# Performance work log

Measured on AMD Instinct MI355X. Metric: run time of the kernel, lower is better.

The kernel has to match this reference:

```python
import math
import jax, jax.numpy as jnp
from jax import lax
import numpy as np

D_MODEL = 1024
BATCH = 16
SEQ = 2048
DEPTH = 4

PLE_DIM = 256
D_FF = 2816
RMS_EPS = 1e-6
N_BRANCH = 3
MIX_W = 512

HG_HEADS = 8
HG_DK = 64
HG_DV = 64
HG_CHUNK = 64
NSA_HEADS = 8
NSA_KV_HEADS = 2
NSA_HD = 64
CMP_LEN = 32
CMP_STRIDE = 16
CMP_HIDDEN = 128
SLC_BLOCK = 64
SLC_TOPN = 8
SLC_QBLOCK = 64
WIN = 256
WIN_QBLOCK = 128
RW_HEADS = 8
RW_HD = 64
RW_DECAY_LORA = 64
RW_A_LORA = 64
RW_GATE_LORA = 128
RW_GN_EPS = 64e-5
REL_BUCKETS = 32
REL_MAX_DIST = 128

HG_W = HG_HEADS * HG_DK
NSA_W = NSA_HEADS * NSA_HD
NSA_KV_W = NSA_KV_HEADS * NSA_HD
RW_W = RW_HEADS * RW_HD
RW_SIZES = (RW_W, RW_W, RW_W, RW_DECAY_LORA, RW_A_LORA, RW_GATE_LORA)
RW_COLS = 3 * RW_W + RW_DECAY_LORA + RW_A_LORA + RW_GATE_LORA
IN_SIZES = (HG_W, HG_W, HG_W, HG_W, NSA_W, NSA_KV_W, NSA_KV_W, NSA_KV_W, NSA_KV_W, NSA_KV_W, NSA_KV_W, 3 * NSA_HEADS, RW_COLS, N_BRANCH * D_MODEL)
IN_COLS = 4 * HG_W + NSA_W + 6 * NSA_KV_W + 3 * NSA_HEADS + RW_COLS + N_BRANCH * D_MODEL


def _split(t, sizes):
    return jnp.split(t, np.cumsum(sizes)[:-1].tolist(), axis=-1)


def rmsnorm(x, g, eps=RMS_EPS):
    xf = x.astype(jnp.float32)
    y = xf * lax.rsqrt(jnp.mean(xf * xf, axis=-1, keepdims=True) + eps)
    return (y * g.astype(jnp.float32)).astype(x.dtype)


def swiglu(x, w_gu, w_d):
    gate, up = jnp.split(x @ w_gu, 2, axis=-1)
    return (jax.nn.silu(gate) * up) @ w_d


def t5_bucket(n):
    n = jnp.maximum(n, 0)
    max_exact = REL_BUCKETS // 2
    nf = jnp.maximum(n, 1).astype(jnp.float32)
    large = max_exact + (jnp.log(nf / max_exact) / math.log(REL_MAX_DIST / max_exact) * (REL_BUCKETS - max_exact)).astype(jnp.int32)
    large = jnp.minimum(large, REL_BUCKETS - 1)
    return jnp.where(n < max_exact, n, large)


def masked_softmax(logits, mask):
    logits = jnp.where(mask, logits.astype(jnp.float32), -jnp.inf)
    m = jnp.max(logits, axis=-1, keepdims=True)
    m = jnp.where(jnp.isfinite(m), m, 0.0)
    e = jnp.exp(logits - m)
    return e / jnp.maximum(jnp.sum(e, axis=-1, keepdims=True), 1e-30)


def hgrn2(q_raw, f_raw, i_raw, g_raw, lb, norm_g):
    B, S, _ = q_raw.shape
    H, C = HG_HEADS, HG_CHUNK
    N = S // C
    f32 = jnp.float32
    z = f_raw.astype(f32)
    lb = jnp.maximum(lb, 0.0)
    log_f = jnp.logaddexp(jax.nn.log_sigmoid(z), jnp.log(lb) + jax.nn.log_sigmoid(-z))
    k = (1.0 - lb) * jax.nn.sigmoid(-z)
    q = jax.nn.silu(q_raw.astype(f32))
    v = i_raw.astype(f32)

    def chunks(t, d):
        return t.reshape(B, N, C, H, d).transpose(1, 0, 3, 2, 4)

    causal = jnp.tril(jnp.ones((C, C), dtype=bool))[:, :, None]

    def step(state, inp):
        qc, kc, vc, lfc = inp
        b = jnp.cumsum(lfc, axis=2)
        decay = jnp.exp(jnp.where(causal, b[:, :, :, None, :] - b[:, :, None, :, :], -jnp.inf))
        scores = jnp.sum(qc[:, :, :, None, :] * kc[:, :, None, :, :] * decay, axis=-1)
        o = scores @ vc + jnp.einsum("bhtd,bhde->bhte", qc * jnp.exp(b), state)
        b_end = b[:, :, -1:, :]
        state = jnp.exp(b_end[:, :, 0, :, None]) * state + jnp.einsum("bhsd,bhse->bhde", kc * jnp.exp(b_end - b), vc)
        return state, o

    state0 = jnp.zeros((B, H, HG_DK, HG_DV), f32)
    _, o = lax.scan(step, state0, (chunks(q, HG_DK), chunks(k, HG_DK), chunks(v, HG_DV), chunks(log_f, HG_DK)))
    o = o.transpose(1, 0, 3, 2, 4).reshape(B, S, H, HG_DV)
    o = o * lax.rsqrt(jnp.mean(o * o, axis=-1, keepdims=True) + RMS_EPS) * norm_g.astype(f32).reshape(H, HG_DV)
    o = o.reshape(B, S, H * HG_DV) * jax.nn.silu(g_raw.astype(f32))
    return o.astype(q_raw.dtype)


def nsa(q_raw, k_cmp, v_cmp, k_slc, v_slc, k_win, v_win, gate_raw, pe, w1, w2, rel_bias):
    B, S, _ = q_raw.shape
    G, HPG, Dh = NSA_KV_HEADS, NSA_HEADS // NSA_KV_HEADS, NSA_HD
    q = q_raw.reshape(B, S, G, HPG, Dh) * (Dh ** -0.5)
    kv = lambda t: t.reshape(B, S, G, Dh)
    pos = jnp.arange(S)

    n_cmp = (S - CMP_LEN) // CMP_STRIDE + 1
    blk_idx = np.arange(n_cmp)[:, None] * CMP_STRIDE + np.arange(CMP_LEN)[None, :]

    def compress(t, pe_, w1_, w2_):
        blocks = t[:, blk_idx] + pe_[None, None, :, None, :]
        hid = jax.nn.silu(jnp.einsum("bnlgd,ldh->bngh", blocks, w1_.reshape(CMP_LEN, Dh, CMP_HIDDEN)))
        return hid @ w2_

    kc = compress(kv(k_cmp), pe[0], w1[0], w2[0])
    vc = compress(kv(v_cmp), pe[1], w1[1], w2[1])
    dist_c = pos[:, None] - jnp.asarray(blk_idx[:, -1])[None, :]
    bias_c = rel_bias[t5_bucket(dist_c)].reshape(S, n_cmp, G, HPG).transpose(2, 3, 0, 1)
    p_cmp = masked_softmax(jnp.einsum("bsghd,bngd->bghsn", q, kc) + bias_c, dist_c >= 0)
    o_cmp = jnp.einsum("bghsn,bngd->bsghd", p_cmp, vc.astype(jnp.float32))

    n_slc = S // SLC_BLOCK
    s_lo = np.arange(n_slc) * SLC_BLOCK
    cover = ((blk_idx[:, :1] <= (s_lo + SLC_BLOCK - 1)[None, :]) & (blk_idx[:, -1:] >= s_lo[None, :])).astype(np.float32)
    imp = jnp.einsum("bghsn,nm->bgsm", p_cmp, jnp.asarray(cover))
    cur = (pos // SLC_BLOCK)[:, None]
    blk = jnp.arange(n_slc)[None, :]
    forced = (blk == 0) | (blk == cur) | (blk == cur - 1)
    score = jnp.where(forced, jnp.inf, jnp.where(blk <= cur, imp, -jnp.inf))
    n_sel = min(SLC_TOPN, n_slc)
    _, sel = lax.top_k(score, n_sel)

    ks = kv(k_slc).reshape(B, n_slc, SLC_BLOCK, G, Dh).transpose(0, 3, 1, 2, 4)
    vs = kv(v_slc).reshape(B, n_slc, SLC_BLOCK, G, Dh).transpose(0, 3, 1, 2, 4)
    n_qb = S // SLC_QBLOCK
    q_b = q.reshape(B, n_qb, SLC_QBLOCK, G, HPG, Dh).transpose(1, 0, 2, 3, 4, 5)
    sel_b = sel.reshape(B, G, n_qb, SLC_QBLOCK, n_sel).transpose(2, 0, 1, 3, 4)
    qpos_b = pos.reshape(n_qb, SLC_QBLOCK)
    bi = jnp.arange(B)[:, None, None, None]
    gi = jnp.arange(G)[None, :, None, None]
    table_g = rel_bias.reshape(REL_BUCKETS, G, HPG).transpose(1, 0, 2)
    n_keys = n_sel * SLC_BLOCK

    def slc_block(args):
        qb, sb, qp = args
        kg = ks[bi, gi, sb].reshape(B, G, SLC_QBLOCK, n_keys, Dh)
        vg = vs[bi, gi, sb].reshape(B, G, SLC_QBLOCK, n_keys, Dh)
        kpos = (sb[..., None] * SLC_BLOCK + jnp.arange(SLC_BLOCK)).reshape(B, G, SLC_QBLOCK, n_keys)
        dist = qp[None, None, :, None] - kpos
        bias = table_g[gi, t5_bucket(dist)].transpose(0, 1, 4, 2, 3)
        logits = jnp.einsum("bqghd,bgqkd->bghqk", qb, kg) + bias
        pr = masked_softmax(logits, (dist >= 0)[:, :, None])
        return jnp.einsum("bghqk,bgqkd->bqghd", pr, vg.astype(jnp.float32))

    o_slc = lax.map(slc_block, (q_b, sel_b, qpos_b)).transpose(1, 0, 2, 3, 4, 5).reshape(B, S, G, HPG, Dh)

    nwb = S // WIN_QBLOCK
    nprev = WIN // WIN_QBLOCK
    kw_len = (nprev + 1) * WIN_QBLOCK

    def band(t):
        tb = jnp.pad(t.reshape(B, nwb, WIN_QBLOCK, G, Dh), ((0, 0), (nprev, 0), (0, 0), (0, 0), (0, 0)))
        return jnp.concatenate([tb[:, j:j + nwb] for j in range(nprev + 1)], axis=2)

    kwb, vwb = band(kv(k_win)), band(kv(v_win))
    ka = np.arange(kw_len)
    rel = nprev * WIN_QBLOCK + np.arange(WIN_QBLOCK)[:, None] - ka[None, :]
    kpos_w = (np.arange(nwb)[:, None] - nprev) * WIN_QBLOCK + ka[None, :]
    mask_w = ((rel >= 0) & (rel < WIN))[None] & (kpos_w >= 0)[:, None, :]
    bias_w = rel_bias[t5_bucket(jnp.asarray(rel))].reshape(WIN_QBLOCK, kw_len, G, HPG).transpose(2, 3, 0, 1)
    qw = q.reshape(B, nwb, WIN_QBLOCK, G, HPG, Dh)
    pw = masked_softmax(jnp.einsum("bnqghd,bnkgd->bnghqk", qw, kwb) + bias_w, jnp.asarray(mask_w)[None, :, None, None])
    o_win = jnp.einsum("bnghqk,bnkgd->bnqghd", pw, vwb.astype(jnp.float32)).reshape(B, S, G, HPG, Dh)

    g = jax.nn.sigmoid(gate_raw.astype(jnp.float32)).reshape(B, S, G, HPG, 3)
    o = g[..., 0:1] * o_cmp + g[..., 1:2] * o_slc + g[..., 2:3] * o_win
    return o.reshape(B, S, NSA_W).astype(q_raw.dtype)


def rwkv7(proj, mu, w0, wB, a0, aB, gB, k_k, k_a, r_k, ln_w, ln_b):
    B, S, _ = proj.shape
    H, N = RW_HEADS, RW_HD
    f32 = jnp.float32
    prev = jnp.pad(proj, ((0, 0), (1, 0), (0, 0)))[:, :-1]
    xm = proj + (prev - proj) * mu
    r, k, v, wl, al, gl = _split(xm, RW_SIZES)
    w = -jax.nn.softplus(-(w0 + jnp.tanh(wl) @ wB)) - 0.5
    decay = jnp.exp(-jnp.exp(w.astype(f32)))
    a = jax.nn.sigmoid(a0 + al @ aB)
    g = jax.nn.sigmoid(gl) @ gB
    hd = lambda t: t.astype(f32).reshape(B, S, H, N)
    kk = hd(k * k_k)
    kk = kk / jnp.maximum(jnp.sqrt(jnp.sum(kk * kk, axis=-1, keepdims=True)), 1e-12)
    k = k * (1.0 + (a - 1.0) * k_a)
    r_h, k_h, v_h, a_h, w_h = hd(r), hd(k), hd(v), hd(a), hd(decay)
    tm = lambda t: t.transpose(1, 0, 2, 3)

    def step(st, inp):
        r_t, w_t, k_t, v_t, kk_t, a_t = inp
        sa = jnp.einsum("bhvk,bhk->bhv", st, -kk_t)
        st = st * w_t[:, :, None, :] + sa[..., None] * (kk_t * a_t)[:, :, None, :] + v_t[..., None] * k_t[:, :, None, :]
        return st, jnp.einsum("bhvk,bhk->bhv", st, r_t)

    st0 = jnp.zeros((B, H, N, N), f32)
    _, y = lax.scan(step, st0, (tm(r_h), tm(w_h), tm(k_h), tm(v_h), tm(kk), tm(a_h)))
    y = y.transpose(1, 0, 2, 3)
    mean = jnp.mean(y, axis=-1, keepdims=True)
    var = jnp.mean(jnp.square(y - mean), axis=-1, keepdims=True)
    y = (y - mean) * lax.rsqrt(var + RW_GN_EPS) * ln_w.astype(f32).reshape(H, N) + ln_b.astype(f32).reshape(H, N)
    y = y + jnp.sum(r_h * k_h * r_k.astype(f32), axis=-1, keepdims=True) * v_h
    return (y.reshape(B, S, H * N) * g.astype(f32)).astype(proj.dtype)


def setup_inputs(seed: int = 0) -> dict:
    key = jax.random.key(seed)
    keys = iter(jax.random.split(key, 40))
    f32 = jnp.float32
    L, D = DEPTH, D_MODEL

    def nrm(shape, scale):
        return jax.random.normal(next(keys), shape, f32) * scale

# ... rest of the reference not shown
```

## Files before the change

kernel.hip:

```cpp
#include <hip/hip_runtime.h>
#include <hip/hip_cooperative_groups.h>
#include <cstdio>
namespace cg = cooperative_groups;

#define LAS __attribute__((address_space(3)))
#define DI __device__ __forceinline__
typedef unsigned short bf16_t;
typedef short bf16x8 __attribute__((ext_vector_type(8)));
typedef float f32x4 __attribute__((ext_vector_type(4)));
typedef float f32x2 __attribute__((ext_vector_type(2)));
typedef float f32x16 __attribute__((ext_vector_type(16)));
typedef unsigned u32x4 __attribute__((ext_vector_type(4)));
typedef unsigned u32x2 __attribute__((ext_vector_type(2)));

constexpr int T_TOK = 32768, SEQ = 2048, NB = 16, DM = 1024, DFF = 2816, DEPTH = 4;
constexpr int PLD = 8448;
constexpr int C_HQ = 0, C_HF = 512, C_HI = 1024, C_HG = 1536, C_NQ = 2048, C_KC = 2560, C_VC = 2688, C_KS = 2816, C_VS = 2944,
              C_KW = 3072, C_VW = 3200, C_RW = 3328, C_MG = 5120, C_NG = 8192, N_WIN = 8192, IN_COLS = 8216;
enum { I_X = 0, I_P, I_F1N, I_F1GU, I_F1D, I_MIXN, I_WIN, I_HGLB, I_HGN, I_PE, I_CW1, I_CW2, I_RELB, I_MU, I_W0, I_WB, I_A0, I_AB, I_GB,
       I_KK, I_KA, I_RK, I_LNW, I_LNB, I_WBR, I_WOUT, I_F2N, I_F2GU, I_F2D, I_PLEN, I_PLEG, I_PLEW, I_FINN, N_INPUTS };

constexpr size_t WS_BAR = 0;
constexpr size_t WS_PEB = 16384;
constexpr size_t WS_WBF = 20480;
constexpr size_t E_GU1 = 0, E_D1 = E_GU1 + 5632ull * 1024, E_IN = E_D1 + 1024ull * 2816, E_BR = E_IN + 8448ull * 1024, E_OUT = E_BR + 3ull * 1024 * 512,
                 E_GU2 = E_GU1, E_D2 = E_D1  , E_PG = E_OUT + 1024ull * 1024, E_PW = E_PG + 1024ull * 1024,
                 E_C1 = E_PW + 1024ull * 256, E_LORA = E_C1 + 2ull * 256 * 1024, E_NG = E_LORA + 1536ull * 256, E_END = E_NG + 256ull * 1024;
constexpr size_t WS_UN = WS_WBF + E_END * 2;
constexpr size_t WS_ORW = WS_UN + (size_t)T_TOK * 1024 * 2;
constexpr size_t WS_XK = WS_ORW + (size_t)T_TOK * 512 * 2;
constexpr size_t WS_XV = WS_XK + 4096ull * 1024 * 2;
constexpr size_t WS_P01 = WS_XV + 4096ull * 1024 * 2;
constexpr size_t WS_KC = WS_P01 + 2ull * 4096 * 256 * 4;
constexpr size_t WS_LACT = WS_KC + 2ull * 16 * 2 * 128 * 64 * 4;
constexpr size_t WS_PROJ = WS_LACT + (size_t)T_TOK * 256 * 2;
constexpr size_t WS_END = WS_PROJ + (size_t)T_TOK * PLD * 2;
constexpr size_t WS_ACT = WS_PROJ;
constexpr size_t WS_PB = WS_PROJ + 200ull * 1024 * 1024;
constexpr size_t WS_TMP = WS_PROJ + 256ull * 1024 * 1024;
constexpr int LDS_BYTES = 144 * 1024;

struct Params {
    const float* in[N_INPUTS];
    float* out;
    unsigned char* ws;
    int ph_lo, ph_hi;
};
typedef const Params __attribute__((address_space(4)))* CP;

DI int tid_() { int t = threadIdx.x; asm volatile("" : "+v"(t)); return t; }
DI int bid_() { int b = blockIdx.x; asm volatile("" : "+s"(b)); return b; }
typedef __bf16 bf16v2 __attribute__((ext_vector_type(2)));
DI float bf2f(bf16_t b) { return __uint_as_float(((unsigned)b) << 16); }
DI unsigned pack2(float lo, float hi) { const f32x2 v = {lo, hi}; return __builtin_bit_cast(unsigned, __builtin_convertvector(v, bf16v2)); }
DI bf16_t f2bf(float f) { return (bf16_t)(pack2(f, 0.f) & 0xFFFFu); }
DI float sigmoidf_(float x) { return __builtin_amdgcn_rcpf(1.0f + __builtin_amdgcn_exp2f(-1.4426950408889634f * x)); }
DI float siluf_(float x) { return x * __builtin_amdgcn_rcpf(1.0f + __builtin_amdgcn_exp2f(-1.4426950408889634f * x)); }
DI float shfl_xor_(float v, int mask, int lane) { return __int_as_float(__builtin_amdgcn_ds_bpermute((lane ^ mask) << 2, __float_as_int(v))); }
DI float dppf_(float v, int) { return v; }
#define DPPF(v, ctrl) __int_as_float(__builtin_amdgcn_mov_dpp(__float_as_int(v), ctrl, 0xF, 0xF, true))
DI float wave_sum(float v) {
    v += DPPF(v, 0xB1); v += DPPF(v, 0x4E); v += DPPF(v, 0x141); v += DPPF(v, 0x140);
    const float s0 = __int_as_float(__builtin_amdgcn_readlane(__float_as_int(v), 0)), s1 = __int_as_float(__builtin_amdgcn_readlane(__float_as_int(v), 16));
    const float s2 = __int_as_float(__builtin_amdgcn_readlane(__float_as_int(v), 32)), s3 = __int_as_float(__builtin_amdgcn_readlane(__float_as_int(v), 48));
    return (s0 + s1) + (s2 + s3);
}

#define MFMA32(a, b, c) __builtin_amdgcn_mfma_f32_32x32x16_bf16((a), (b), (c), 0, 0, 0)
namespace pg8 {
constexpr int BM = 256, BK = 64, HALF = 128, HTB = HALF * BK * 2, STAGE_BYTES = 8 * HTB, NXCD = 8, WGM = 8;
DI int lds_byte(int r, int c) { const int st = (r >> 4) * 2 + (c >> 5), rr = r & 15, cc = c & 31, ob = rr * 64 + cc * 2; return st * 1024 + (ob ^ (((ob >> 9) & 1) << 5)); }
DI void stage_rc(int b, int& R, int& C) { const int st = b / 1024, sb = b % 1024, swz = sb ^ (((sb >> 9) & 1) << 5); R = (st >> 1) * 16 + swz / 64; C = (st & 1) * 32 + (swz % 64) / 2; }
DI int perm32(int rho) { const int n = rho >> 4, i = rho & 15; return 8 * (i >> 2) + 4 * n + (i & 3); }
struct Unit { int pm, pn; };
struct Gemm { const bf16_t* A; const bf16_t* Bt; int M, N, K, lda; };
struct StaticOrder {
    int nM, nN, nwg, G, c;
// ... 129 lines not shown
        EPI_LOOP_PERM({ f32x4 a = v0, b = v1;
            if (is_mg) { for (int j = 0; j < 4; ++j) { a[j] = sigmoidf_(a[j]); b[j] = sigmoidf_(b[j]); } }
            u32x4 w; w.x = pack2(a[0], a[1]); w.y = pack2(a[2], a[3]); w.z = pack2(b[0], b[1]); w.w = pack2(b[2], b[3]);
            *(u32x4*)(O + (size_t)row * PLD + col) = w;
            if (is_cmp) { const int c = col - C_KC, kv = c >> 7, gg = (c >> 6) & 1, d = c & 63, bb = row >> 11, s = row & 2047, jj = s >> 4, l = s & 15;
                bf16_t* X = kv ? XV : XK; *(u32x4*)(X + ((size_t)((bb * 128 + jj) * 2 + gg)) * 1024 + l * 64 + d) = w; } })
    } };
struct EpiMerge { static constexpr bool PERM = true; bf16_t* MRG; const bf16_t* PROJ; int J;
    DI void operator()(const AccT& acc, const pg8::Unit& u, int wr, int wc, int fr, int fq) const {
        EPI_LOOP_PERM({ const u32x4 gt = *(const u32x4*)(PROJ + (size_t)row * PLD + C_MG + J * 1024 + col);
            u32x4* mp = (u32x4*)(MRG + (size_t)row * DM + col); u32x4 old = (u32x4){0u, 0u, 0u, 0u}; if (J > 0) old = *mp;
            float r[8]; const float x[8] = {v0[0], v0[1], v0[2], v0[3], v1[0], v1[1], v1[2], v1[3]};
            _Pragma("unroll") for (int j = 0; j < 8; ++j) { const unsigned gw = gt[j >> 1], ow = old[j >> 1];
                const float gf = (j & 1) ? __uint_as_float(gw & 0xFFFF0000u) : __uint_as_float(gw << 16);
                const float of = (j & 1) ? __uint_as_float(ow & 0xFFFF0000u) : __uint_as_float(ow << 16);
                r[j] = of + gf * x[j]; }
            u32x4 w; w.x = pack2(r[0], r[1]); w.y = pack2(r[2], r[3]); w.z = pack2(r[4], r[5]); w.w = pack2(r[6], r[7]); *mp = w; })
    } };
struct EpiF32 { static constexpr bool PERM = false; float* C; static constexpr int ldc = 256;
    DI void operator()(const AccT& acc, const pg8::Unit& u, int wr, int wc, int fr, int fq) const {
        EPI_LOOP_NAT({ *(f32x4*)(C + (size_t)row * ldc + col) = v; })
    } };
template <int LDC> struct EpiBf16 { static constexpr bool PERM = true; bf16_t* O; static constexpr int ldc = LDC;
    DI void operator()(const AccT& acc, const pg8::Unit& u, int wr, int wc, int fr, int fq) const {
        EPI_LOOP_PERM({ u32x4 w; w.x = pack2(v0[0], v0[1]); w.y = pack2(v0[2], v0[3]); w.z = pack2(v1[0], v1[1]); w.w = pack2(v1[2], v1[3]);
            *(u32x4*)(O + (size_t)row * ldc + col) = w; })
    } };
struct EpiPleGate { static constexpr bool PERM = false; float* H; const bf16_t* TMP;
    DI void operator()(const AccT& acc, const pg8::Unit& u, int wr, int wc, int fr, int fq) const {
        EPI_LOOP_NAT({ const u32x2 tw = *(const u32x2*)(TMP + (size_t)row * DM + col); f32x4* p = (f32x4*)(H + (size_t)row * DM + col); f32x4 h = *p;
            h[0] += sigmoidf_(v[0]) * __uint_as_float(tw.x << 16); h[1] += sigmoidf_(v[1]) * __uint_as_float(tw.x & 0xFFFF0000u);
            h[2] += sigmoidf_(v[2]) * __uint_as_float(tw.y << 16); h[3] += sigmoidf_(v[3]) * __uint_as_float(tw.y & 0xFFFF0000u); *p = h; })
    } };

struct EpiLora { static constexpr bool PERM = true; bf16_t* EWA; bf16_t* G;
    DI void operator()(const AccT& acc, const pg8::Unit& u, int wr, int wc, int fr, int fq) const {
        const bool isg = u.pn >= 4; bf16_t* O = isg ? G - 1024 : EWA; const int ld = isg ? 512 : 1024;
        EPI_LOOP_PERM({ u32x4 w; w.x = pack2(v0[0], v0[1]); w.y = pack2(v0[2], v0[3]); w.z = pack2(v1[0], v1[1]); w.w = pack2(v1[2], v1[3]);
            *(u32x4*)(O + (size_t)row * ld + col) = w; })
    } };

template <class Epi> DI void run_gemm(unsigned char* smem, const bf16_t* A, int lda, const bf16_t* Bt, int M, int N, int K, const Epi& E, int coff = 0) {
    __syncthreads();
    pg8::Gemm g; g.A = A; g.Bt = Bt; g.M = M; g.N = N; g.K = K; g.lda = lda;
    pg8::StaticOrder S; S.init(M, N, (int)gridDim.x, (bid_() + coff) % (int)gridDim.x);
    pg8::gemm_phase<Epi>((LAS unsigned char*)smem, g, S, E);
    __syncthreads();
}

struct MapId { DI int operator()(int n) const { return n; } };
struct MapGU { DI int operator()(int n) const { const int q = n >> 3, e = n & 7; return e < 4 ? 4 * q + e : DFF + 4 * q + (e - 4); } };
struct MapIn { DI int operator()(int n) const { return n < 3328 ? n : n + 24; } };
struct MapNg { DI int operator()(int n) const { return n < 24 ? 3328 + n : -1; } };
template <int TN, class Map> __device__ __forceinline__ void transpose_cvt_t(unsigned char* smem, const float* src, int ldsrc, bf16_t* dst, int K, int Nd, Map map) {
    float* tile = (float*)smem;
    constexpr int RPP = 512 / TN;
    const int tid = tid_(), ntk = K / 64, nt = ntk * (Nd / TN);
    for (int t = bid_(); t < nt; t += gridDim.x) {
        const int n0 = (t / ntk) * TN, k0 = (t % ntk) * 64;
        const int nn = tid % TN, sc = map(n0 + nn);
#pragma unroll
        for (int p = 0; p < 64 / RPP; ++p) { const int kk = (tid / TN) + p * RPP; tile[kk * (TN + 1) + nn] = sc >= 0 ? src[(size_t)(k0 + kk) * ldsrc + sc] : 0.f; }
        __syncthreads();
#pragma unroll
        for (int p = 0; p < TN / 16; ++p) { const int nn2 = (tid >> 5) + p * 16, kk2 = (tid & 31) * 2;
            *(unsigned*)(dst + (size_t)(n0 + nn2) * K + k0 + kk2) = pack2(tile[kk2 * (TN + 1) + nn2], tile[(kk2 + 1) * (TN + 1) + nn2]); }
        __syncthreads();
    }
}
template <class Map> __device__ __forceinline__ void transpose_cvt(unsigned char* smem, const float* src, int ldsrc, bf16_t* dst, int K, int Nd, Map map) {
    if ((Nd & 255) == 0) transpose_cvt_t<256>(smem, src, ldsrc, dst, K, Nd, map); else transpose_cvt_t<64>(smem, src, ldsrc, dst, K, Nd, map);
}
__device__ __forceinline__ void convert_layer_weights(unsigned char* smem, CP p, int L) {
    bf16_t* W = (bf16_t*)(p->ws + WS_WBF);
    transpose_cvt(smem, p->in[I_F1GU] + (size_t)L * DM * 2 * DFF, 2 * DFF, W + E_GU1, DM, 2 * DFF, MapGU());
    transpose_cvt(smem, p->in[I_F1D] + (size_t)L * DFF * DM, DM, W + E_D1, DFF, DM, MapId());
    transpose_cvt(smem, p->in[I_WIN] + (size_t)L * DM * IN_COLS, IN_COLS, W + E_IN, DM, N_WIN, MapIn());
    transpose_cvt(smem, p->in[I_WIN] + (size_t)L * DM * IN_COLS, IN_COLS, W + E_NG, DM, 256, MapNg());
    for (int j = 0; j < 3; ++j) transpose_cvt(smem, p->in[I_WBR] + ((size_t)L * 3 + j) * 512 * DM, DM, W + E_BR + (size_t)j * 1024 * 512, 512, DM, MapId());
    transpose_cvt(smem, p->in[I_WOUT] + (size_t)L * DM * DM, DM, W + E_OUT, DM, DM, MapId());
    for (int i = bid_() * 512 + tid_(); i < 1536 * 256; i += gridDim.x * 512) { const int n = i >> 8, k = i & 255; float w = 0.f;
        if (n < 512) { if (k < 64) w = p->in[I_WB][((size_t)L * 64 + k) * 512 + n]; }
        else if (n < 1024) { if (k >= 64 && k < 128) w = p->in[I_AB][((size_t)L * 64 + (k - 64)) * 512 + (n - 512)]; }
        else { if (k >= 128) w = p->in[I_GB][((size_t)L * 128 + (k - 128)) * 512 + (n - 1024)]; }
        W[E_LORA + i] = f2bf(w); }
    transpose_cvt(smem, p->in[I_PLEG] + (size_t)L * DM * DM, DM, W + E_PG, DM, DM, MapId());
    transpose_cvt(smem, p->in[I_PLEW] + (size_t)L * 256 * DM, DM, W + E_PW, 256, DM, MapId());
    for (int kv = 0; kv < 2; ++kv) for (int hf = 0; hf < 2; ++hf)
        transpose_cvt(smem, p->in[I_CW1] + ((size_t)(L * 2 + kv) * 2048 + hf * 1024) * 128, 128, W + E_C1 + ((size_t)kv * 256 + hf * 128) * 1024, 1024, 128, MapId());
    if (bid_() == gridDim.x - 1 && tid_() < 256) {
        const int kv = tid_() >> 7, hc = tid_() & 127;
        const float* pe = p->in[I_PE] + (size_t)(L * 2 + kv) * 2048; const float* w1 = p->in[I_CW1] + (size_t)(L * 2 + kv) * 2048 * 128 + hc;
        float s = 0.f; for (int i = 0; i < 2048; ++i) s += pe[i] * w1[(size_t)i * 128];
        ((float*)(p->ws + WS_PEB))[kv * 128 + hc] = s;
    }
}

__device__ __forceinline__ void convert_ffn2_weights(unsigned char* smem, CP p, int L) {
    bf16_t* W = (bf16_t*)(p->ws + WS_WBF);
    transpose_cvt(smem, p->in[I_F2GU] + (size_t)L * DM * 2 * DFF, 2 * DFF, W + E_GU2, DM, 2 * DFF, MapGU());
    transpose_cvt(smem, p->in[I_F2D] + (size_t)L * DFF * DM, DM, W + E_D2, DFF, DM, MapId());
}
__device__ __forceinline__ void lora_act(CP p, int L) {
    const bf16_t* PROJ = (const bf16_t*)(p->ws + WS_PROJ); bf16_t* LACT = (bf16_t*)(p->ws + WS_LACT);
    const float* mu = p->in[I_MU] + (size_t)L * 1792 + 1536;
    for (int i = bid_() * 512 + tid_(); i < T_TOK * 32; i += gridDim.x * 512) {
        const int t = i >> 5, j0 = (i & 31) * 8; const bf16_t* row = PROJ + (size_t)t * PLD + C_RW + 1536 + j0;
        const u32x4 cur = *(const u32x4*)row; u32x4 prv = {0u, 0u, 0u, 0u}; if ((t & (SEQ - 1)) != 0) prv = *(const u32x4*)(row - PLD);
        float r[8];
#pragma unroll
        for (int e = 0; e < 8; ++e) { const float x1 = (e & 1) ? __uint_as_float(cur[e >> 1] & 0xFFFF0000u) : __uint_as_float(cur[e >> 1] << 16);
            const float xp = (e & 1) ? __uint_as_float(prv[e >> 1] & 0xFFFF0000u) : __uint_as_float(prv[e >> 1] << 16);
            float xm = x1 + (xp - x1) * mu[j0 + e];
            if (j0 < 64) xm = tanhf(xm); else if (j0 >= 128) xm = sigmoidf_(xm);
            r[e] = xm; }
        u32x4 w; w.x = pack2(r[0], r[1]); w.y = pack2(r[2], r[3]); w.z = pack2(r[4], r[5]); w.w = pack2(r[6], r[7]);
        *(u32x4*)(LACT + (size_t)t * 256 + j0) = w;
    }
}

__device__ __forceinline__ void rmsnorm_rows(const float* hin, float* hcopy, const float* g, bf16_t* un, float* outf) {
    const int lane = tid_() & 63, gw = bid_() * 8 + (tid_() >> 6), nw = gridDim.x * 8;
    f32x4 gv[4];
#pragma unroll
    for (int i = 0; i < 4; ++i) gv[i] = *(const f32x4*)(g + lane * 4 + i * 256);
    for (int row = gw; row < T_TOK; row += nw) {
        f32x4 x[4]; float ss = 0.f;
#pragma unroll
        for (int i = 0; i < 4; ++i) { x[i] = *(const f32x4*)(hin + (size_t)row * DM + lane * 4 + i * 256); ss += x[i][0] * x[i][0] + x[i][1] * x[i][1] + x[i][2] * x[i][2] + x[i][3] * x[i][3]; }
        ss = wave_sum(ss);
        const float rs = rsqrtf(ss * (1.0f / DM) + 1e-6f);
#pragma unroll
        for (int i = 0; i < 4; ++i) {
            const f32x4 y = x[i] * rs * gv[i];
            if (hcopy) *(f32x4*)(hcopy + (size_t)row * DM + lane * 4 + i * 256) = x[i];
            if (un) { u32x2 w; w.x = pack2(y[0], y[1]); w.y = pack2(y[2], y[3]); *(u32x2*)(un + (size_t)row * DM + lane * 4 + i * 256) = w; }
            if (outf) *(f32x4*)(outf + (size_t)row * DM + lane * 4 + i * 256) = y;
        }
    }
}
__device__ __forceinline__ void cvt_f32_bf16(const float* src, bf16_t* dst, size_t n4) {
    for (size_t i = (size_t)bid_() * 512 + tid_(); i < n4; i += (size_t)gridDim.x * 512) {
        const f32x4 v = *(const f32x4*)(src + i * 4); u32x2 w; w.x = pack2(v[0], v[1]); w.y = pack2(v[2], v[3]); *(u32x2*)(dst + i * 4) = w; }
}

__device__ __forceinline__ void finalize_cmp(unsigned char* smem, CP p, int L) {
    float* hid = (float*)smem + (tid_() >> 6) * 128;
    const int lane = tid_() & 63, gw = bid_() * 8 + (tid_() >> 6), nw = gridDim.x * 8;
    const float* peb = (const float*)(p->ws + WS_PEB);
    const int total = 2 * 16 * 2 * 128, iters = (total + nw - 1) / nw;
    for (int it = 0; it < iters; ++it) {
        const int id = gw + it * nw; const bool ok = id < total;
        const int n = id & 127, gg = (id >> 7) & 1, bb = (id >> 8) & 15, kv = (id >> 12) & 1;
        if (ok && n < 127) {
            const float* Pm = (const float*)(p->ws + WS_P01) + (size_t)kv * 4096 * 256;
            const size_t r0 = (size_t)((bb * 128 + n) * 2 + gg) * 256, r1 = (size_t)((bb * 128 + n + 1) * 2 + gg) * 256;
#pragma unroll
            for (int q = 0; q < 2; ++q) { const int hc = lane + q * 64; hid[hc] = siluf_(Pm[r0 + hc] + Pm[r1 + 128 + hc] + peb[kv * 128 + hc]); }
        }
        __syncthreads();
        if (ok) {
            float o = 0.f;
            if (n < 127) { const float* w2 = p->in[I_CW2] + (size_t)(L * 2 + kv) * 128 * 64 + lane;
                for (int hc = 0; hc < 128; ++hc) o += hid[hc] * w2[hc * 64]; }
            ((float*)(p->ws + WS_KC))[((((size_t)kv * 16 + bb) * 2 + gg) * 128 + n) * 64 + lane] = o;
        }
        __syncthreads();
    }
}

__device__ __forceinline__ void hgrn_scan(unsigned char* smem, CP p, int L, int b, int h) {
    float* F = (float*)smem; float* Kx = F + 2048; float* Q = Kx + 2048; float* V = Q + 2048; float* PO = V + 2048;
    const int tid = tid_(), e = tid & 63, wv = tid >> 6, C = h * 64 + e;
    float lb;
    { const float* hl = p->in[I_HGLB]; const float a0 = hl[C], a1 = hl[512 + C], a2 = hl[1024 + C], a3 = hl[1536 + C];
      const float mx = fmaxf(fmaxf(a0, a1), fmaxf(a2, a3)); const float e0 = __expf(a0 - mx), e1 = __expf(a1 - mx), e2 = __expf(a2 - mx), e3 = __expf(a3 - mx);
      const float inv = 1.0f / (e0 + e1 + e2 + e3); float acc = 0.f; if (L >= 1) acc += e1; if (L >= 2) acc += e2; if (L >= 3) acc += e3; lb = fmaxf(acc * inv, 0.f); }
    const float ng = p->in[I_HGN][L * 512 + C];
    bf16_t* base = (bf16_t*)(p->ws + WS_PROJ) + (size_t)b * SEQ * PLD + C;
    f32x2 S0 = {0.f, 0.f}, S1 = {0.f, 0.f}, S2 = {0.f, 0.f}, S3 = {0.f, 0.f};
    bf16_t pz[4], pq[4], pi[4], pg[4];
#define HG_PREFETCH(T0) do { _Pragma("unroll") for (int i = 0; i < 4; ++i) { const bf16_t* row = base + (size_t)((T0) + wv * 4 + i) * PLD; \
        pz[i] = row[C_HF]; pq[i] = row[C_HQ]; pi[i] = row[C_HI]; pg[i] = row[C_HG]; } } while (0)
    HG_PREFETCH(0);
    for (int t0 = 0; t0 < SEQ; t0 += 32) {
        float gr[4];
#pragma unroll
        for (int i = 0; i < 4; ++i) { const int t = wv * 4 + i;
            const float z = bf2f(pz[i]), qr = bf2f(pq[i]), vi = bf2f(pi[i]); gr[i] = bf2f(pg[i]);
            const float sg = sigmoidf_(z); F[t * 64 + e] = sg + lb * (1.0f - sg); Kx[t * 64 + e] = (1.0f - lb) * (1.0f - sg); Q[t * 64 + e] = siluf_(qr); V[t * 64 + e] = vi; }
        __syncthreads();
        if (t0 + 32 < SEQ) HG_PREFETCH(t0 + 32);
#pragma unroll 4
        for (int t = 0; t < 32; ++t) {
            const f32x4 f0 = *(const f32x4*)(F + t * 64 + wv * 8), f1 = *(const f32x4*)(F + t * 64 + wv * 8 + 4);
            const f32x4 k0 = *(const f32x4*)(Kx + t * 64 + wv * 8), k1 = *(const f32x4*)(Kx + t * 64 + wv * 8 + 4);
            const f32x4 q0 = *(const f32x4*)(Q + t * 64 + wv * 8), q1 = *(const f32x4*)(Q + t * 64 + wv * 8 + 4);
            const float v = V[t * 64 + e]; const f32x2 vv = {v, v};
            S0 = (f32x2){f0[0], f0[1]} * S0 + (f32x2){k0[0], k0[1]} * vv; S1 = (f32x2){f0[2], f0[3]} * S1 + (f32x2){k0[2], k0[3]} * vv;
            S2 = (f32x2){f1[0], f1[1]} * S2 + (f32x2){k1[0], k1[1]} * vv; S3 = (f32x2){f1[2], f1[3]} * S3 + (f32x2){k1[2], k1[3]} * vv;
            f32x2 o2 = (f32x2){q0[0], q0[1]} * S0 + (f32x2){q0[2], q0[3]} * S1 + (f32x2){q1[0], q1[1]} * S2 + (f32x2){q1[2], q1[3]} * S3;
            PO[(t * 8 + wv) * 64 + e] = o2[0] + o2[1];
        }
        __syncthreads();
#pragma unroll
        for (int i = 0; i < 4; ++i) { const int t = wv * 4 + i;
            float o = 0.f;
#pragma unroll
            for (int q = 0; q < 8; ++q) o += PO[(t * 8 + q) * 64 + e];
            const float ss = wave_sum(o * o); const float rs = rsqrtf(ss * (1.0f / 64.0f) + 1e-6f);
            base[(size_t)(t0 + t) * PLD + C_HQ] = f2bf(o * rs * ng * siluf_(gr[i])); }
        __syncthreads();
    }
#undef HG_PREFETCH
}

DI float dpp_xor1(float v) { return __int_as_float(__builtin_amdgcn_mov_dpp(__float_as_int(v), 0xB1, 0xF, 0xF, true)); }
DI float dpp_xor2(float v) { return __int_as_float(__builtin_amdgcn_mov_dpp(__float_as_int(v), 0x4E, 0xF, 0xF, true)); }
// ... 389 lines not shown
            f32x16 sc0, sc1; qk_tile(KT, qf, qi, hl, sc0, sc1);
            if (w == 0) mask_tile<false, false, true, false>(sc0, sc1, lut, qpos, k0, hl, true, QS);
            else if (w == 1) mask_tile<false, false, false, false>(sc0, sc1, lut, qpos, k0, hl, true, QS);
            else if (w < 4) mask_tile<true, false, false, false>(sc0, sc1, lut, qpos, k0, hl, true, QS);
            else mask_tile<true, true, false, false>(sc0, sc1, lut, qpos, k0, hl, true, QS);
            flash_update(st, sc0, sc1, VT, KTS, qi, hl);
            __syncthreads();
            if (w < 4) kv_store(kr, KT, VT);
            __syncthreads();
        }
        const float lt = st.l + shfl_xor_(st.l, 32, lane); const float sc = g2 / fmaxf(lt, 1e-30f);
#pragma unroll
        for (int i = 0; i < 16; ++i) { fin0[i] = PARK[i * 64] + st.o0[i] * sc; fin1[i] = PARK[(16 + i) * 64] + st.o1[i] * sc; }
    }
#pragma unroll
    for (int i4 = 0; i4 < 4; ++i4) {
        u32x2 w0; w0.x = pack2(fin0[4 * i4], fin0[4 * i4 + 1]); w0.y = pack2(fin0[4 * i4 + 2], fin0[4 * i4 + 3]);
        u32x2 w1; w1.x = pack2(fin1[4 * i4], fin1[4 * i4 + 1]); w1.y = pack2(fin1[4 * i4 + 2], fin1[4 * i4 + 3]);
        *(u32x2*)(qrow + ocol + head * 64 + 8 * i4 + 4 * hl) = w0;
        *(u32x2*)(qrow + ocol + head * 64 + 32 + 8 * i4 + 4 * hl) = w1;
    }
}

constexpr int PH_PER_LAYER = 15, PH_TOTAL = DEPTH * PH_PER_LAYER + 1;
enum { S_PREP = 0, S_GU1, S_D1, S_NORM_MIX, S_WIN, S_CMP, S_LORA, S_SCAN, S_MERGE, S_OUT, S_NORM2, S_GU2, S_D2, S_NORM_PLE, S_PLEG, S_FINAL };

__device__ __forceinline__ void run_phase(unsigned char* smem, CP p, int ph) {
    const bool fin = (ph == DEPTH * PH_PER_LAYER);
    const int L = fin ? 0 : ph / PH_PER_LAYER; const int sub = fin ? S_FINAL : ph % PH_PER_LAYER;
    unsigned char* ws = p->ws; float* H = p->out;
    bf16_t* W = (bf16_t*)(ws + WS_WBF); bf16_t* UN = (bf16_t*)(ws + WS_UN); bf16_t* PROJ = (bf16_t*)(ws + WS_PROJ); bf16_t* ACT = (bf16_t*)(ws + WS_ACT);
    bf16_t* TMP = (bf16_t*)(ws + WS_TMP); bf16_t* PBF = (bf16_t*)(ws + WS_PB); bf16_t* ORW = (bf16_t*)(ws + WS_ORW);
    bf16_t* XK = (bf16_t*)(ws + WS_XK); bf16_t* XV = (bf16_t*)(ws + WS_XV); float* P01 = (float*)(ws + WS_P01);
    if (sub == S_PREP) convert_layer_weights(smem, p, L);
    if (sub == S_NORM_MIX) convert_ffn2_weights(smem, p, L);
    if (sub == S_NORM2) cvt_f32_bf16(p->in[I_P] + (size_t)L * T_TOK * 256, PBF, (size_t)T_TOK * 256 / 4);
    if (sub == S_CMP) lora_act(p, L);
    if (sub == S_LORA) finalize_cmp(smem, p, L);
    if (sub == S_NORM_PLE) { EpiBf16<DM> e; e.O = TMP; run_gemm(smem, PBF, 256, W + E_PW, T_TOK, DM, 256, e); }
    if (sub == S_PREP || sub == S_NORM_MIX || sub == S_NORM2 || sub == S_NORM_PLE || sub == S_FINAL) {
        const float* hin = (sub == S_PREP && L == 0) ? p->in[I_X] : H; float* hcopy = (sub == S_PREP && L == 0) ? H : nullptr;
        const float* g = sub == S_PREP ? p->in[I_F1N] + L * DM : sub == S_NORM_MIX ? p->in[I_MIXN] + L * DM : sub == S_NORM2 ? p->in[I_F2N] + L * DM : sub == S_NORM_PLE ? p->in[I_PLEN] + L * DM : p->in[I_FINN];
        rmsnorm_rows(hin, hcopy, g, sub == S_FINAL ? nullptr : UN, sub == S_FINAL ? H : nullptr);
    } else if (sub == S_GU1 || sub == S_GU2) {
        EpiSwiglu e; e.O = ACT; run_gemm(smem, UN, DM, W + (sub == S_GU1 ? E_GU1 : E_GU2), T_TOK, 2 * DFF, DM, e);
    } else if (sub == S_D1 || sub == S_D2 || sub == S_OUT) {
        EpiResid e; e.H = H; e.scale = sub == S_OUT ? 1.0f : 0.5f;
        run_gemm(smem, sub == S_OUT ? UN : ACT, sub == S_OUT ? DM : DFF, W + (sub == S_D1 ? E_D1 : sub == S_D2 ? E_D2 : E_OUT), T_TOK, DM, sub == S_OUT ? DM : DFF, e);
    } else if (sub == S_WIN) {
        EpiProj e; e.O = PROJ; e.XK = XK; e.XV = XV; run_gemm(smem, UN, DM, W + E_IN, T_TOK, N_WIN, DM, e);
    } else if (sub == S_CMP) {
#pragma nounroll
        for (int kv = 0; kv < 2; ++kv) { EpiF32 e; e.C = P01 + (size_t)kv * 4096 * 256;
            run_gemm(smem, kv ? XV : XK, 1024, W + E_C1 + (size_t)kv * 256 * 1024, 4096, 256, 1024, e); }
        { EpiBf16<PLD> e; e.O = PROJ + C_NG; run_gemm(smem, UN, DM, W + E_NG, T_TOK, 256, DM, e, 128); }
    } else if (sub == S_LORA) {
        EpiLora e; e.EWA = UN; e.G = ORW;
        run_gemm(smem, (const bf16_t*)(ws + WS_LACT), 256, W + E_LORA, T_TOK, 1536, 256, e);
    } else if (sub == S_SCAN) {
        for (int item = bid_(); item < 256; item += gridDim.x) {
            __syncthreads();
            if (item < 128) rwkv_chunked(smem, p, L, item >> 3, item & 7); else hgrn_scan(smem, p, L, (item - 128) >> 3, (item - 128) & 7);
        }
        unsigned* ctr = (unsigned*)(ws + 14336) + L * 64;
        volatile unsigned* slot = (volatile unsigned*)(smem + 141 * 1024);
        for (;;) {
            __syncthreads();
            if (tid_() == 0) *slot = __hip_atomic_fetch_add(ctr, 1u, __ATOMIC_RELAXED, __HIP_MEMORY_SCOPE_AGENT);
            __syncthreads();
            const unsigned idx = *slot;
            if (idx >= 1024u) break;
            const int bg = idx & 31, qb = 31 - (int)(idx >> 5);
            nsa_item(smem, p, L, bg >> 1, bg & 1, qb, C_NQ);
        }
    } else if (sub == S_MERGE) {
#pragma nounroll
        for (int j = 0; j < 3; ++j) { EpiMerge e; e.MRG = UN; e.PROJ = PROJ; e.J = j;
            const bf16_t* A = j == 0 ? PROJ + C_HQ : (j == 1 ? PROJ + C_NQ : ORW);
            run_gemm(smem, A, j == 2 ? 512 : PLD, W + E_BR + (size_t)j * 1024 * 512, T_TOK, DM, 512, e); }
    } else if (sub == S_PLEG) {
        EpiPleGate e; e.H = H; e.TMP = TMP; run_gemm(smem, UN, DM, W + E_PG, T_TOK, DM, DM, e);
    }
}

#define XB_TMO      128
#define XB_XCNT(j)  (256  + 64 * (j))
#define XB_XSUB(j)  (1280 + 64 * (j))
#define XB_XGEN(j)  (2304 + 64 * (j))
#define XB_TOP      3328
#define XB_TOPGEN   3392
#define XCD_BAR_WORDS 3456
#define XB_SPIN_CAP (1u << 20)
DI unsigned xb_ld(unsigned* p)              { return __hip_atomic_load(p, __ATOMIC_RELAXED, __HIP_MEMORY_SCOPE_AGENT); }
DI unsigned xb_add(unsigned* p, unsigned v) { return __hip_atomic_fetch_add(p, v, __ATOMIC_RELAXED, __HIP_MEMORY_SCOPE_AGENT); }
DI unsigned xb_xcc_id() { return (unsigned)__builtin_amdgcn_s_getreg((3 << 11) | 20) & 0xFu; }
#define XB_SPIN(cond, bar) do { unsigned _sp = 0; while (cond) { __builtin_amdgcn_s_sleep(1); \
    if ((++_sp & 255u) == 0u) { if (xb_ld(&(bar)[XB_TMO])) break; if (_sp > XB_SPIN_CAP) { atomicAdd(&(bar)[XB_TMO], 1u); break; } } } } while (0)
struct XcdBarrier { unsigned* bar; unsigned x; volatile LAS unsigned* st; };
DI XcdBarrier xcd_barrier_post(unsigned* bar, volatile LAS unsigned* st) {
    XcdBarrier b; b.bar = bar; b.x = xb_xcc_id(); b.st = st;
    if (threadIdx.x == 0) (void)xb_add(&bar[XB_XCNT(b.x)], 1u);
    return b;
}
DI void xcd_barrier_complete(unsigned* bar, unsigned x, unsigned& nloc, unsigned& nx) {
    const unsigned G = gridDim.x * gridDim.y * gridDim.z;
    unsigned sum, cnt, mine, sp = 0u;
    for (;;) {
// ... 94 lines not shown
```

Baseline: 13.38 ms.

## Balance weight conversion across blocks, split PE-bias reduction, stage compressor weights in LDS

Transpose-convert tile assignment now carries a running offset so successive weight conversions start on different blocks, which spreads the tail imbalance. The positional-embedding bias dot product, previously done serially by one block over 2048 inputs, is split across 16 blocks into partial sums that finalize_cmp adds back together. The workspace is enlarged to hold those partials. finalize_cmp stages the second compressor weight matrix in LDS and uses two accumulators. RMSNorm processes two rows per wave for more memory-level parallelism, and the second compress GEMM gets a block offset so it starts on different blocks than the first.

```diff
diff --git a/kernel.hip b/kernel.hip
--- a/kernel.hip
+++ b/kernel.hip
@@ -22,7 +22,7 @@
 
 constexpr size_t WS_BAR = 0;
 constexpr size_t WS_PEB = 16384;
-constexpr size_t WS_WBF = 20480;
+constexpr size_t WS_WBF = 32768;
 constexpr size_t E_GU1 = 0, E_D1 = E_GU1 + 5632ull * 1024, E_IN = E_D1 + 1024ull * 2816, E_BR = E_IN + 8448ull * 1024, E_OUT = E_BR + 3ull * 1024 * 512,
                  E_GU2 = E_GU1, E_D2 = E_D1  , E_PG = E_OUT + 1024ull * 1024, E_PW = E_PG + 1024ull * 1024,
                  E_C1 = E_PW + 1024ull * 256, E_LORA = E_C1 + 2ull * 256 * 1024, E_NG = E_LORA + 1536ull * 256, E_END = E_NG + 256ull * 1024;
@@ -258,11 +258,13 @@
 struct MapGU { DI int operator()(int n) const { const int q = n >> 3, e = n & 7; return e < 4 ? 4 * q + e : DFF + 4 * q + (e - 4); } };
 struct MapIn { DI int operator()(int n) const { return n < 3328 ? n : n + 24; } };
 struct MapNg { DI int operator()(int n) const { return n < 24 ? 3328 + n : -1; } };
-template <int TN, class Map> __device__ __forceinline__ void transpose_cvt_t(unsigned char* smem, const float* src, int ldsrc, bf16_t* dst, int K, int Nd, Map map) {
+template <int TN, class Map> __device__ __forceinline__ void transpose_cvt_t(unsigned char* smem, const float* src, int ldsrc, bf16_t* dst, int K, int Nd, Map map, int& toff) {
     float* tile = (float*)smem;
     constexpr int RPP = 512 / TN;
     const int tid = tid_(), ntk = K / 64, nt = ntk * (Nd / TN);
-    for (int t = bid_(); t < nt; t += gridDim.x) {
+    const int G = (int)gridDim.x, first = (bid_() + G - (toff % G)) % G;
+    toff += nt;
+    for (int t = first; t < nt; t += G) {
         const int n0 = (t / ntk) * TN, k0 = (t % ntk) * 64;
         const int nn = tid % TN, sc = map(n0 + nn);
 #pragma unroll
@@ -274,38 +276,41 @@
         __syncthreads();
     }
 }
-template <class Map> __device__ __forceinline__ void transpose_cvt(unsigned char* smem, const float* src, int ldsrc, bf16_t* dst, int K, int Nd, Map map) {
-    if ((Nd & 255) == 0) transpose_cvt_t<256>(smem, src, ldsrc, dst, K, Nd, map); else transpose_cvt_t<64>(smem, src, ldsrc, dst, K, Nd, map);
+template <class Map> __device__ __forceinline__ void transpose_cvt(unsigned char* smem, const float* src, int ldsrc, bf16_t* dst, int K, int Nd, Map map, int& toff) {
+    if ((Nd & 255) == 0) transpose_cvt_t<256>(smem, src, ldsrc, dst, K, Nd, map, toff); else transpose_cvt_t<64>(smem, src, ldsrc, dst, K, Nd, map, toff);
 }
 __device__ __forceinline__ void convert_layer_weights(unsigned char* smem, CP p, int L) {
-    bf16_t* W = (bf16_t*)(p->ws + WS_WBF);
-    transpose_cvt(smem, p->in[I_F1GU] + (size_t)L * DM * 2 * DFF, 2 * DFF, W + E_GU1, DM, 2 * DFF, MapGU());
-    transpose_cvt(smem, p->in[I_F1D] + (size_t)L * DFF * DM, DM, W + E_D1, DFF, DM, MapId());
-    transpose_cvt(smem, p->in[I_WIN] + (size_t)L * DM * IN_COLS, IN_COLS, W + E_IN, DM, N_WIN, MapIn());
-    transpose_cvt(smem, p->in[I_WIN] + (size_t)L * DM * IN_COLS, IN_COLS, W + E_NG, DM, 256, MapNg());
-    for (int j = 0; j < 3; ++j) transpose_cvt(smem, p->in[I_WBR] + ((size_t)L * 3 + j) * 512 * DM, DM, W + E_BR + (size_t)j * 1024 * 512, 512, DM, MapId());
-    transpose_cvt(smem, p->in[I_WOUT] + (size_t)L * DM * DM, DM, W + E_OUT, DM, DM, MapId());
+    bf16_t* W = (bf16_t*)(p->ws + WS_WBF); int toff = 0;
+    transpose_cvt(smem, p->in[I_F1GU] + (size_t)L * DM * 2 * DFF, 2 * DFF, W + E_GU1, DM, 2 * DFF, MapGU(), toff);
+    transpose_cvt(smem, p->in[I_F1D] + (size_t)L * DFF * DM, DM, W + E_D1, DFF, DM, MapId(), toff);
+    transpose_cvt(smem, p->in[I_WIN] + (size_t)L * DM * IN_COLS, IN_COLS, W + E_IN, DM, N_WIN, MapIn(), toff);
+    transpose_cvt(smem, p->in[I_WIN] + (size_t)L * DM * IN_COLS, IN_COLS, W + E_NG, DM, 256, MapNg(), toff);
+    for (int j = 0; j < 3; ++j) transpose_cvt(smem, p->in[I_WBR] + ((size_t)L * 3 + j) * 512 * DM, DM, W + E_BR + (size_t)j * 1024 * 512, 512, DM, MapId(), toff);
+    transpose_cvt(smem, p->in[I_WOUT] + (size_t)L * DM * DM, DM, W + E_OUT, DM, DM, MapId(), toff);
     for (int i = bid_() * 512 + tid_(); i < 1536 * 256; i += gridDim.x * 512) { const int n = i >> 8, k = i & 255; float w = 0.f;
         if (n < 512) { if (k < 64) w = p->in[I_WB][((size_t)L * 64 + k) * 512 + n]; }
         else if (n < 1024) { if (k >= 64 && k < 128) w = p->in[I_AB][((size_t)L * 64 + (k - 64)) * 512 + (n - 512)]; }
         else { if (k >= 128) w = p->in[I_GB][((size_t)L * 128 + (k - 128)) * 512 + (n - 1024)]; }
         W[E_LORA + i] = f2bf(w); }
-    transpose_cvt(smem, p->in[I_PLEG] + (size_t)L * DM * DM, DM, W + E_PG, DM, DM, MapId());
-    transpose_cvt(smem, p->in[I_PLEW] + (size_t)L * 256 * DM, DM, W + E_PW, 256, DM, MapId());
+    transpose_cvt(smem, p->in[I_PLEG] + (size_t)L * DM * DM, DM, W + E_PG, DM, DM, MapId(), toff);
+    transpose_cvt(smem, p->in[I_PLEW] + (size_t)L * 256 * DM, DM, W + E_PW, 256, DM, MapId(), toff);
     for (int kv = 0; kv < 2; ++kv) for (int hf = 0; hf < 2; ++hf)
-        transpose_cvt(smem, p->in[I_CW1] + ((size_t)(L * 2 + kv) * 2048 + hf * 1024) * 128, 128, W + E_C1 + ((size_t)kv * 256 + hf * 128) * 1024, 1024, 128, MapId());
-    if (bid_() == gridDim.x - 1 && tid_() < 256) {
-        const int kv = tid_() >> 7, hc = tid_() & 127;
-        const float* pe = p->in[I_PE] + (size_t)(L * 2 + kv) * 2048; const float* w1 = p->in[I_CW1] + (size_t)(L * 2 + kv) * 2048 * 128 + hc;
-        float s = 0.f; for (int i = 0; i < 2048; ++i) s += pe[i] * w1[(size_t)i * 128];
-        ((float*)(p->ws + WS_PEB))[kv * 128 + hc] = s;
-    }
+        transpose_cvt(smem, p->in[I_CW1] + ((size_t)(L * 2 + kv) * 2048 + hf * 1024) * 128, 128, W + E_C1 + ((size_t)kv * 256 + hf * 128) * 1024, 1024, 128, MapId(), toff);
+    { const int q = (int)gridDim.x - 1 - bid_(); const int tid = tid_();
+      if (q >= 0 && q < 16 && tid < 256) {
+        const int kv = tid >> 7, hc = tid & 127;
+        const float* pe = p->in[I_PE] + (size_t)(L * 2 + kv) * 2048 + q * 128; const float* w1 = p->in[I_CW1] + ((size_t)(L * 2 + kv) * 2048 + q * 128) * 128 + hc;
+        float s0 = 0.f, s1 = 0.f, s2 = 0.f, s3 = 0.f;
+#pragma unroll 4
+        for (int i = 0; i < 128; i += 4) { s0 += pe[i] * w1[(size_t)i * 128]; s1 += pe[i + 1] * w1[(size_t)(i + 1) * 128]; s2 += pe[i + 2] * w1[(size_t)(i + 2) * 128]; s3 += pe[i + 3] * w1[(size_t)(i + 3) * 128]; }
+        ((float*)(p->ws + WS_PEB))[(q * 2 + kv) * 128 + hc] = (s0 + s1) + (s2 + s3);
+      } }
 }
 
 __device__ __forceinline__ void convert_ffn2_weights(unsigned char* smem, CP p, int L) {
-    bf16_t* W = (bf16_t*)(p->ws + WS_WBF);
-    transpose_cvt(smem, p->in[I_F2GU] + (size_t)L * DM * 2 * DFF, 2 * DFF, W + E_GU2, DM, 2 * DFF, MapGU());
-    transpose_cvt(smem, p->in[I_F2D] + (size_t)L * DFF * DM, DM, W + E_D2, DFF, DM, MapId());
+    bf16_t* W = (bf16_t*)(p->ws + WS_WBF); int toff = 0;
+    transpose_cvt(smem, p->in[I_F2GU] + (size_t)L * DM * 2 * DFF, 2 * DFF, W + E_GU2, DM, 2 * DFF, MapGU(), toff);
+    transpose_cvt(smem, p->in[I_F2D] + (size_t)L * DFF * DM, DM, W + E_D2, DFF, DM, MapId(), toff);
 }
 __device__ __forceinline__ void lora_act(CP p, int L) {
     const bf16_t* PROJ = (const bf16_t*)(p->ws + WS_PROJ); bf16_t* LACT = (bf16_t*)(p->ws + WS_LACT);
@@ -330,19 +335,26 @@
     f32x4 gv[4];
 #pragma unroll
     for (int i = 0; i < 4; ++i) gv[i] = *(const f32x4*)(g + lane * 4 + i * 256);
-    for (int row = gw; row < T_TOK; row += nw) {
-        f32x4 x[4]; float ss = 0.f;
-#pragma unroll
-        for (int i = 0; i < 4; ++i) { x[i] = *(const f32x4*)(hin + (size_t)row * DM + lane * 4 + i * 256); ss += x[i][0] * x[i][0] + x[i][1] * x[i][1] + x[i][2] * x[i][2] + x[i][3] * x[i][3]; }
-        ss = wave_sum(ss);
-        const float rs = rsqrtf(ss * (1.0f / DM) + 1e-6f);
-#pragma unroll
-        for (int i = 0; i < 4; ++i) {
-            const f32x4 y = x[i] * rs * gv[i];
-            if (hcopy) *(f32x4*)(hcopy + (size_t)row * DM + lane * 4 + i * 256) = x[i];
-            if (un) { u32x2 w; w.x = pack2(y[0], y[1]); w.y = pack2(y[2], y[3]); *(u32x2*)(un + (size_t)row * DM + lane * 4 + i * 256) = w; }
-            if (outf) *(f32x4*)(outf + (size_t)row * DM + lane * 4 + i * 256) = y;
-        }
+    for (int row0 = gw * 2; row0 < T_TOK; row0 += nw * 2) {
+        f32x4 x[2][4]; float ss[2] = {0.f, 0.f};
+#pragma unroll
+        for (int r = 0; r < 2; ++r)
+#pragma unroll
+            for (int i = 0; i < 4; ++i) x[r][i] = *(const f32x4*)(hin + (size_t)(row0 + r) * DM + lane * 4 + i * 256);
+#pragma unroll
+        for (int r = 0; r < 2; ++r) {
+#pragma unroll
+            for (int i = 0; i < 4; ++i) ss[r] += x[r][i][0] * x[r][i][0] + x[r][i][1] * x[r][i][1] + x[r][i][2] * x[r][i][2] + x[r][i][3] * x[r][i][3];
+            ss[r] = wave_sum(ss[r]); }
+#pragma unroll
+        for (int r = 0; r < 2; ++r) { const int row = row0 + r; const float rs = rsqrtf(ss[r] * (1.0f / DM) + 1e-6f);
+#pragma unroll
+            for (int i = 0; i < 4; ++i) {
+                const f32x4 y = x[r][i] * rs * gv[i];
+                if (hcopy) *(f32x4*)(hcopy + (size_t)row * DM + lane * 4 + i * 256) = x[r][i];
+                if (un) { u32x2 w; w.x = pack2(y[0], y[1]); w.y = pack2(y[2], y[3]); *(u32x2*)(un + (size_t)row * DM + lane * 4 + i * 256) = w; }
+                if (outf) *(f32x4*)(outf + (size_t)row * DM + lane * 4 + i * 256) = y;
+            } }
     }
 }
 __device__ __forceinline__ void cvt_f32_bf16(const float* src, bf16_t* dst, size_t n4) {
@@ -352,8 +364,12 @@
 
 __device__ __forceinline__ void finalize_cmp(unsigned char* smem, CP p, int L) {
     float* hid = (float*)smem + (tid_() >> 6) * 128;
+    float* W2L = (float*)(smem + 4096);
     const int lane = tid_() & 63, gw = bid_() * 8 + (tid_() >> 6), nw = gridDim.x * 8;
     const float* peb = (const float*)(p->ws + WS_PEB);
+    { const float* w2g = p->in[I_CW2] + (size_t)L * 2 * 128 * 64;
+      for (int i = tid_(); i < 2 * 128 * 64 / 4; i += 512) *(f32x4*)(W2L + i * 4) = *(const f32x4*)(w2g + i * 4); }
+    __syncthreads();
     const int total = 2 * 16 * 2 * 128, iters = (total + nw - 1) / nw;
     for (int it = 0; it < iters; ++it) {
         const int id = gw + it * nw; const bool ok = id < total;
@@ -362,14 +378,16 @@
             const float* Pm = (const float*)(p->ws + WS_P01) + (size_t)kv * 4096 * 256;
             const size_t r0 = (size_t)((bb * 128 + n) * 2 + gg) * 256, r1 = (size_t)((bb * 128 + n + 1) * 2 + gg) * 256;
 #pragma unroll
-            for (int q = 0; q < 2; ++q) { const int hc = lane + q * 64; hid[hc] = siluf_(Pm[r0 + hc] + Pm[r1 + 128 + hc] + peb[kv * 128 + hc]); }
+            for (int q = 0; q < 2; ++q) { const int hc = lane + q * 64; float pb_ = 0.f; for (int s16 = 0; s16 < 16; ++s16) pb_ += peb[(s16 * 2 + kv) * 128 + hc];
+                hid[hc] = siluf_(Pm[r0 + hc] + Pm[r1 + 128 + hc] + pb_); }
         }
         __syncthreads();
         if (ok) {
-            float o = 0.f;
-            if (n < 127) { const float* w2 = p->in[I_CW2] + (size_t)(L * 2 + kv) * 128 * 64 + lane;
-                for (int hc = 0; hc < 128; ++hc) o += hid[hc] * w2[hc * 64]; }
-            ((float*)(p->ws + WS_KC))[((((size_t)kv * 16 + bb) * 2 + gg) * 128 + n) * 64 + lane] = o;
+            float o0 = 0.f, o1 = 0.f;
+            if (n < 127) { const float* w2 = W2L + kv * 8192 + lane;
+#pragma unroll 8
+                for (int hc = 0; hc < 128; hc += 2) { o0 += hid[hc] * w2[hc * 64]; o1 += hid[hc + 1] * w2[(hc + 1) * 64]; } }
+            ((float*)(p->ws + WS_KC))[((((size_t)kv * 16 + bb) * 2 + gg) * 128 + n) * 64 + lane] = o0 + o1;
         }
         __syncthreads();
     }
@@ -865,7 +883,7 @@
     } else if (sub == S_CMP) {
 #pragma nounroll
         for (int kv = 0; kv < 2; ++kv) { EpiF32 e; e.C = P01 + (size_t)kv * 4096 * 256;
-            run_gemm(smem, kv ? XV : XK, 1024, W + E_C1 + (size_t)kv * 256 * 1024, 4096, 256, 1024, e); }
+            run_gemm(smem, kv ? XV : XK, 1024, W + E_C1 + (size_t)kv * 256 * 1024, 4096, 256, 1024, e, kv ? 240 : 0); }
         { EpiBf16<PLD> e; e.O = PROJ + C_NG; run_gemm(smem, UN, DM, W + E_NG, T_TOK, 256, DM, e, 128); }
     } else if (sub == S_LORA) {
         EpiLora e; e.EWA = UN; e.G = ORW;
```

Result: no change. 13.12 ms (-1.9%).
